# Optimization experiments

Measured on AMD Instinct MI355X. Metric: run time of the kernel, lower is better.

## Reference

```python
import jax, jax.numpy as jnp
from jax import lax

D_MODEL = 1024
BATCH = 4
SEQ = 8192
DEPTH = 1

N_META = 16
HEAD_DIM = 64
SB_HEADS = D_MODEL // (2 * HEAD_DIM)
RW_HEADS = D_MODEL // (2 * HEAD_DIM)
SB_WIDTH = SB_HEADS * HEAD_DIM
RW_WIDTH = RW_HEADS * HEAD_DIM
DECAY_LORA = 64
AAA_LORA = 64
GATE_LORA = 128
RW_SHIFT_WIDTH = 3 * RW_WIDTH + DECAY_LORA + AAA_LORA + GATE_LORA
P_IN = 3 * SB_WIDTH + RW_SHIFT_WIDTH + 2 * D_MODEL
D_FF = -(-8 * D_MODEL // (3 * 256)) * 256
Q_BLOCK = 128
RMS_EPS = 1e-6
GN_EPS = 64e-5


def rms_norm(x, g):
    xf = x.astype(jnp.float32)
    y = xf * lax.rsqrt(jnp.mean(xf * xf, axis=-1, keepdims=True) + RMS_EPS)
    return (y * g.astype(jnp.float32)).astype(x.dtype)


def token_shift(p, mu):
    prev = jnp.pad(p, ((0, 0), (1, 0), (0, 0)))[:, :-1]
    return p + mu * (prev - p)


def sb_block(q_blk, q_pos, k, v):
    T = k.shape[2]
    z = jnp.einsum('bhqd,bhsd->bhqs', q_blk, k).astype(jnp.float32) * (HEAD_DIM ** -0.5)
    visible = jnp.arange(T)[None, :] < q_pos[:, None]
    neg_log_1m_beta = jnp.where(visible, jax.nn.softplus(z), 0.0)
    between = lax.cumsum(neg_log_1m_beta, axis=3, reverse=True) - neg_log_1m_beta
    weights = jnp.where(visible, jnp.exp(jax.nn.log_sigmoid(z) - between), 0.0)
    return jnp.einsum('bhqs,bhsd->bhqd', weights.astype(v.dtype), v)


def stick_breaking_attention(q, k, v):
    B, T, _ = q.shape
    S = T - N_META
    nb = S // Q_BLOCK
    to_heads = lambda t: t.reshape(B, T, SB_HEADS, HEAD_DIM).transpose(0, 2, 1, 3)
    q, k, v = to_heads(q), to_heads(k), to_heads(v)
    lead = sb_block(q[:, :, :N_META], jnp.arange(N_META), k, v)
    qb = q[:, :, N_META:].reshape(B, SB_HEADS, nb, Q_BLOCK, HEAD_DIM).transpose(2, 0, 1, 3, 4)
    starts = N_META + Q_BLOCK * jnp.arange(nb)
    body = lambda args: sb_block(args[0], args[1] + jnp.arange(Q_BLOCK), k, v)
    out = lax.map(body, (qb, starts))
    out = out.transpose(1, 2, 0, 3, 4).reshape(B, SB_HEADS, S, HEAD_DIM)
    o = jnp.concatenate([lead, out], axis=2)
    return o.transpose(0, 2, 1, 3).reshape(B, T, SB_WIDTH)


def rwkv7_scan(r, decay, k, v, kk, a):
    B, T, H, N = r.shape

    def step(S, inp):
        r_t, w_t, k_t, v_t, kk_t, a_t = inp
        sa = jnp.einsum('bhvk,bhk->bhv', S, -kk_t)
        S = (S * w_t[:, :, None, :] + sa[..., None] * (kk_t * a_t)[:, :, None, :]
             + v_t[..., None] * k_t[:, :, None, :])
        y = jnp.einsum('bhvk,bhk->bhv', S, r_t)
        return S, y

    xs = tuple(jnp.moveaxis(t, 1, 0) for t in (r, decay, k, v, kk, a))
    S0 = jnp.zeros((B, H, N, N), jnp.float32)
    _, ys = lax.scan(step, S0, xs)
    return jnp.moveaxis(ys, 0, 1)


def rwkv7_time_mix(r, k, v, xw, xa, xg, decay_up, decay_base, aaa_up, aaa_base, gate_up,
                   k_k, k_a, r_k, ln_gain, ln_bias):
    B, T, _ = r.shape
    f32 = jnp.float32
    heads = lambda t: t.astype(f32).reshape(B, T, RW_HEADS, HEAD_DIM)
    w_log = -jax.nn.softplus(-(decay_base + jnp.tanh(xw) @ decay_up)) - 0.5
    decay = jnp.exp(-jnp.exp(w_log.astype(f32)))
    a = jax.nn.sigmoid(aaa_base + xa @ aaa_up)
    g = jax.nn.sigmoid(xg) @ gate_up
    kk = heads(k * k_k)
    kk = kk / jnp.maximum(jnp.sqrt(jnp.sum(kk * kk, axis=-1, keepdims=True)), 1e-12)
    k = k * (1.0 + (a - 1.0) * k_a)
    rh, kh, vh, ah = heads(r), heads(k), heads(v), heads(a)
    y = rwkv7_scan(rh, heads(decay), kh, vh, kk, ah)
    mu = jnp.mean(y, axis=-1, keepdims=True)
    var = jnp.mean(jnp.square(y - mu), axis=-1, keepdims=True)
    y = ((y - mu) * lax.rsqrt(var + GN_EPS)).reshape(B, T, RW_WIDTH)
    y = y * ln_gain.astype(f32) + ln_bias.astype(f32)
    bonus = jnp.sum(rh * kh * r_k.astype(f32), axis=-1, keepdims=True) * vh
    y = (y + bonus.reshape(B, T, RW_WIDTH)) * g.astype(f32)
    return y.astype(r.dtype)


def setup_inputs(seed: int = 0) -> dict:
    key = jax.random.key(seed)
    ks = jax.random.split(key, 26)
    nrm = lambda k, shape, s: jax.random.normal(k, shape, jnp.float32) * s
    L = DEPTH
    return {
        'x': nrm(ks[0], (BATCH, SEQ, D_MODEL), 1.0),
        'meta_tokens': nrm(ks[1], (N_META, D_MODEL), 1.0),
        'norm_mix_pre': 1.0 + nrm(ks[2], (L, D_MODEL), 0.05),
        'norm_mix_post': 1.0 + nrm(ks[3], (L, D_MODEL), 0.05),
        'w_in': nrm(ks[4], (L, D_MODEL, P_IN), D_MODEL ** -0.5),
        'rw_shift_mu': jax.random.uniform(ks[5], (L, RW_SHIFT_WIDTH), jnp.float32),
        'rw_decay_up': nrm(ks[6], (L, DECAY_LORA, RW_WIDTH), 0.5 * DECAY_LORA ** -0.5),
        'rw_decay_base': jax.random.uniform(ks[7], (L, RW_WIDTH), jnp.float32, -6.0, -1.0),
        'rw_aaa_up': nrm(ks[8], (L, AAA_LORA, RW_WIDTH), AAA_LORA ** -0.5),
        'rw_aaa_base': nrm(ks[9], (L, RW_WIDTH), 0.1),
        'rw_gate_up': nrm(ks[10], (L, GATE_LORA, RW_WIDTH), GATE_LORA ** -0.5),
        'rw_k_k': 0.85 + nrm(ks[11], (L, RW_WIDTH), 0.1),
        'rw_k_a': 1.0 + nrm(ks[12], (L, RW_WIDTH), 0.1),
        'rw_r_k': nrm(ks[13], (L, RW_HEADS, HEAD_DIM), 0.1),
        'rw_ln_gain': 1.0 + nrm(ks[14], (L, RW_WIDTH), 0.05),
        'rw_ln_bias': nrm(ks[15], (L, RW_WIDTH), 0.02),
        'w_branch_sb': nrm(ks[16], (L, SB_WIDTH, D_MODEL), SB_WIDTH ** -0.5),
        'w_branch_rw': nrm(ks[17], (L, RW_WIDTH, D_MODEL), RW_WIDTH ** -0.5),
        'w_out': nrm(ks[18], (L, D_MODEL, D_MODEL), D_MODEL ** -0.5),
        'norm_ffn_pre': 1.0 + nrm(ks[19], (L, D_MODEL), 0.05),
        'norm_ffn_post': 1.0 + nrm(ks[20], (L, D_MODEL), 0.05),
        'w_ffn_gate': nrm(ks[21], (L, D_MODEL, D_FF), D_MODEL ** -0.5),
        'w_ffn_up': nrm(ks[22], (L, D_MODEL, D_FF), D_MODEL ** -0.5),
        'w_ffn_down': nrm(ks[23], (L, D_FF, D_MODEL), D_FF ** -0.5),
    }


def reference(x, meta_tokens, norm_mix_pre, norm_mix_post, w_in, rw_shift_mu, rw_decay_up,
              rw_decay_base, rw_aaa_up, rw_aaa_base, rw_gate_up, rw_k_k, rw_k_a, rw_r_k,
              rw_ln_gain, rw_ln_bias, w_branch_sb, w_branch_rw, w_out, norm_ffn_pre,
              norm_ffn_post, w_ffn_gate, w_ffn_up, w_ffn_down):
    B = x.shape[0]
    meta = jnp.broadcast_to(meta_tokens[None].astype(x.dtype), (B, N_META, D_MODEL))
    h = jnp.concatenate([meta, x], axis=1)
    cut = [3 * SB_WIDTH, 3 * SB_WIDTH + RW_SHIFT_WIDTH, 3 * SB_WIDTH + RW_SHIFT_WIDTH + D_MODEL]
    rw_cut = [RW_WIDTH, 2 * RW_WIDTH, 3 * RW_WIDTH, 3 * RW_WIDTH + DECAY_LORA,
              3 * RW_WIDTH + DECAY_LORA + AAA_LORA]
    for l in range(DEPTH):
        u = rms_norm(h, norm_mix_pre[l]) @ w_in[l]
        u_sb, u_rw, gate_sb, gate_rw = jnp.split(u, cut, axis=-1)
        sq, sk, sv = jnp.split(u_sb, 3, axis=-1)
        o_sb = stick_breaking_attention(sq, sk, sv)
        u_rw = token_shift(u_rw, rw_shift_mu[l])
        rr, rk, rv, rxw, rxa, rxg = jnp.split(u_rw, rw_cut, axis=-1)
        o_rw = rwkv7_time_mix(rr, rk, rv, rxw, rxa, rxg, rw_decay_up[l], rw_decay_base[l],
                              rw_aaa_up[l], rw_aaa_base[l], rw_gate_up[l], rw_k_k[l], rw_k_a[l],
                              rw_r_k[l], rw_ln_gain[l], rw_ln_bias[l])
        merged = (jax.nn.sigmoid(gate_sb) * (o_sb @ w_branch_sb[l])
                  + jax.nn.sigmoid(gate_rw) * (o_rw @ w_branch_rw[l]))
        h = h + rms_norm(merged @ w_out[l], norm_mix_post[l])
        f = rms_norm(h, norm_ffn_pre[l])
        f = (jax.nn.silu(f @ w_ffn_gate[l]) * (f @ w_ffn_up[l])) @ w_ffn_down[l]
        h = h + rms_norm(f, norm_ffn_post[l])
    return h[:, N_META:]
```

## Files before the change

kernel.hip:

```cpp
#include <hip/hip_runtime.h>
#include <hip/hip_cooperative_groups.h>
#include <cstdio>
#include <cstdint>
#include <type_traits>
namespace cg = cooperative_groups;

#ifndef MULTI_LAUNCH
#define MULTI_LAUNCH 0
#endif

typedef unsigned short bf16_t;
typedef short bf16x8 __attribute__((ext_vector_type(8)));
typedef float f32x4 __attribute__((ext_vector_type(4)));
typedef float f32x2 __attribute__((ext_vector_type(2)));
typedef unsigned u32x2 __attribute__((ext_vector_type(2)));
typedef unsigned u32x4 __attribute__((ext_vector_type(4)));
typedef _Float16 h16x2 __attribute__((ext_vector_type(2)));
typedef _Float16 h16x4 __attribute__((ext_vector_type(4)));
typedef _Float16 h16x8 __attribute__((ext_vector_type(8)));

constexpr int D = 1024, NB = 4, SEQ = 8192, NMETA = 16, T = SEQ + NMETA, TP = 8320, MP = NB * TP, MS = NB * SEQ;
constexpr int PIN = 5376, DFF = 2816, NH = 8, RWS = 1792;
constexpr float RMS_EPS = 1e-6f, GN_EPS = 64e-5f;

// ... 191 lines not shown
            PG8_LDB(B1, 0, 1); PG8_STAGE(PG8_SB(0, 0), b2, voffB);
            PG8_BAR; PG8_WAIT_L(0); PG8_MMA(0, 1, At, B1); PG8_BAR;
            PG8_LDA(At, 0, 1); PG8_STAGE(PG8_SA(0, 0), a2, voffA);
            PG8_BAR; PG8_WAIT_L(0); PG8_MMA(1, 0, At, B0); PG8_BAR; PG8_SCHED;
            PG8_STAGE(PG8_SB(0, 1), b2 + hstep, voffB);
            PG8_WAIT_V(6); PG8_BAR; PG8_MMA(1, 1, At, B1); PG8_BAR;
            PG8_LDB(B0, 1, 0); PG8_SCHED; PG8_LDA(At, 1, 0); PG8_STAGE(PG8_SA(0, 1), a2 + hstep, voffA);
            PG8_WAIT_L(8); PG8_BAR; PG8_WAIT_L(0); PG8_MMA(0, 0, At, B0); PG8_BAR; PG8_SCHED;
            PG8_LDB(B1, 1, 1); PG8_STAGE(PG8_SB(1, 0), b3, voffB);
            PG8_BAR; PG8_WAIT_L(0); PG8_MMA(0, 1, At, B1); PG8_BAR;
            PG8_LDA(At, 1, 1); PG8_STAGE(PG8_SA(1, 0), a3, voffA);
            PG8_BAR; PG8_WAIT_L(0); PG8_MMA(1, 0, At, B0); PG8_BAR; PG8_SCHED;
            PG8_STAGE(PG8_SB(1, 1), b3 + hstep, voffB);
            PG8_WAIT_V(6); PG8_BAR; PG8_MMA(1, 1, At, B1); PG8_BAR;
        }
        {
            const int brow = cur.pm * BM, bcol = cur.pn * BM;
#pragma unroll
            for (int ai = 0; ai < 2; ++ai)
#pragma unroll
                for (int m = 0; m < 4; ++m) {
#pragma unroll
                    for (int bj = 0; bj < 2; ++bj)
                        E(brow + ai * HALF + wr * 64 + m * 16 + fr, bcol + bj * HALF + wc * 32, fq, acc[ai][bj][m][0], acc[ai][bj][m][1]);
                    asm volatile("" ::: "memory");
                }
        }
        if (!has_next) break;
#pragma unroll
        for (int a = 0; a < 2; ++a)
#pragma unroll
            for (int b = 0; b < 2; ++b)
#pragma unroll
                for (int m = 0; m < 4; ++m)
#pragma unroll
                    for (int n = 0; n < 2; ++n) acc[a][b][m][n] = (f32x4){0.f, 0.f, 0.f, 0.f};
        cur = nxt; cA = nA; cB = nB; ++ui;
    }
    PG8_WAIT_V(0);
    if (wr == 0) PG8_BAR;
    PG8_BAR;
#undef PG8_SA
#undef PG8_SB
#undef PG8_STAGE
#undef PG8_LDA
#undef PG8_LDB
#undef PG8_MMA
#undef PG8_WAIT_V
#undef PG8_WAIT_L
#undef PG8_BAR
#undef PG8_SCHED
}

struct EpiInProj {
    bf16_t* qkv; _Float16* urw; bf16_t* gates;
    __device__ __forceinline__ void one(int row, int col, const f32x4& v) const {
        if (col < 1536) {
            const int which = col >> 9, hc = col & 511, h = hc >> 6, d = hc & 63, b = row / TP, t = row - b * TP;
            const float s = which == 0 ? 0.125f : 1.0f;
            u32x2 w; w.x = pk_bf16(v[0] * s, v[1] * s); w.y = pk_bf16(v[2] * s, v[3] * s);
            *(u32x2*)(qkv + (size_t)which * (QKV_ONE / 2) + ((size_t)(b * NH + h) * TP + t) * 64 + d) = w;
        } else if (col < 3328) {
            h16x4 o; o[0] = (_Float16)v[0]; o[1] = (_Float16)v[1]; o[2] = (_Float16)v[2]; o[3] = (_Float16)v[3];
            *(h16x4*)(urw + (size_t)row * RWS + (col - 1536)) = o;
        } else {
            const int b = row / TP, t = row - b * TP;
            if (t >= NMETA && t < T) {
                u32x2 w; w.x = pk_bf16(sigmoidf_(v[0]), sigmoidf_(v[1])); w.y = pk_bf16(sigmoidf_(v[2]), sigmoidf_(v[3]));
                *(u32x2*)(gates + (size_t)(b * SEQ + t - NMETA) * 2048 + (col - 3328)) = w;
            }
        }
    }
    __device__ __forceinline__ void operator()(int row, int col32, int fq, const f32x4& v0, const f32x4& v1) const {
        if (col32 >= 1536 && col32 < 3072) {
            const int c = col32 - 1536, pos = (c & ~63) + fq * 16 + ((c & 63) >> 4) * 4;
            h16x8 o;
#pragma unroll
            for (int j = 0; j < 4; ++j) { o[j] = (_Float16)v0[j]; o[4 + j] = (_Float16)v1[j]; }
            *(h16x8*)(urw + (size_t)row * RWS + pos) = o;
        } else { one(row, col32 + 4 * fq, v0); one(row, col32 + 16 + 4 * fq, v1); }
    }
};
struct EpiBranch1 {
    float* t1; const bf16_t* gates;
    __device__ __forceinline__ void one(int row, int col, const f32x4& v) const {
        const u32x2 g = *(const u32x2*)(gates + (size_t)row * 2048 + col);
        f32x4 o; o[0] = v[0] * __uint_as_float(g.x << 16); o[1] = v[1] * __uint_as_float(g.x & 0xffff0000u); o[2] = v[2] * __uint_as_float(g.y << 16); o[3] = v[3] * __uint_as_float(g.y & 0xffff0000u);
        *(f32x4*)(t1 + (size_t)row * D + col) = o;
    }
    __device__ __forceinline__ void operator()(int row, int col32, int fq, const f32x4& v0, const f32x4& v1) const { one(row, col32 + 4 * fq, v0); one(row, col32 + 16 + 4 * fq, v1); }
};
struct EpiBranch2 {
    const float* t1; const bf16_t* gates; bf16_t* m;
    __device__ __forceinline__ void one(int row, int col, const f32x4& v) const {
        const u32x2 g = *(const u32x2*)(gates + (size_t)row * 2048 + 1024 + col);
        const f32x4 a = *(const f32x4*)(t1 + (size_t)row * D + col);
        f32x4 o; o[0] = a[0] + v[0] * __uint_as_float(g.x << 16); o[1] = a[1] + v[1] * __uint_as_float(g.x & 0xffff0000u); o[2] = a[2] + v[2] * __uint_as_float(g.y << 16); o[3] = a[3] + v[3] * __uint_as_float(g.y & 0xffff0000u);
        u32x2 w; w.x = pk_bf16(o[0], o[1]); w.y = pk_bf16(o[2], o[3]);
        *(u32x2*)(m + (size_t)row * D + col) = w;
    }
    __device__ __forceinline__ void operator()(int row, int col32, int fq, const f32x4& v0, const f32x4& v1) const { one(row, col32 + 4 * fq, v0); one(row, col32 + 16 + 4 * fq, v1); }
};
struct EpiF32 {
    float* o;
    __device__ __forceinline__ void operator()(int row, int col32, int fq, const f32x4& v0, const f32x4& v1) const {
        *(f32x4*)(o + (size_t)row * D + col32 + 4 * fq) = v0; *(f32x4*)(o + (size_t)row * D + col32 + 16 + 4 * fq) = v1;
    }
};
struct EpiGU {
    bf16_t* act;
    __device__ __forceinline__ void operator()(int row, int col32, int fq, const f32x4& v0, const f32x4& v1) const {
        float o[4];
#pragma unroll
        for (int j = 0; j < 4; ++j) o[j] = v0[j] * sigmoidf_(v0[j]) * v1[j];
        u32x2 w; w.x = pk_bf16(o[0], o[1]); w.y = pk_bf16(o[2], o[3]);
        *(u32x2*)(act + (size_t)row * DFF + (col32 >> 5) * 16 + 4 * fq) = w;
    }
};

__device__ __forceinline__ void transpose_tile(const float* __restrict__ src, int K, int N, bf16_t* __restrict__ dst, int ldd, int koff, int mode, int tile) {
    float* scr = (float*)smem;
    const int ntn = N / 128, kb = tile / ntn, nb = tile % ntn, k0 = kb * 64, n0 = nb * 128, tid = threadIdx.x;
    f32x4 v[4];
#pragma unroll
    for (int i = 0; i < 4; ++i) { const int idx = tid + 512 * i, kk = idx >> 5, n4 = idx & 31; v[i] = *(const f32x4*)(src + (size_t)(k0 + kk) * N + n0 + n4 * 4); }
#pragma unroll
    for (int i = 0; i < 4; ++i) { const int idx = tid + 512 * i, kk = idx >> 5, n4 = idx & 31;
#pragma unroll
        for (int c = 0; c < 4; ++c) scr[kk * 129 + n4 * 4 + c] = v[i][c]; }
    __syncthreads();
#pragma unroll
    for (int i = 0; i < 2; ++i) {
        const int o = tid + 512 * i, n = o >> 3, kc = (o & 7) * 8;
        u32x4 w;
        w.x = pk_bf16(scr[(kc + 0) * 129 + n], scr[(kc + 1) * 129 + n]); w.y = pk_bf16(scr[(kc + 2) * 129 + n], scr[(kc + 3) * 129 + n]);
        w.z = pk_bf16(scr[(kc + 4) * 129 + n], scr[(kc + 5) * 129 + n]); w.w = pk_bf16(scr[(kc + 6) * 129 + n], scr[(kc + 7) * 129 + n]);
        const int f = n0 + n;
        const int drow = mode == 0 ? f : ((f >> 4) * 32 + (mode == 2 ? 16 : 0) + (f & 15));
        *(u32x4*)(dst + (size_t)drow * ldd + koff + k0 + kc) = w;
    }
    __syncthreads();
}

__device__ __forceinline__ void phase0(const Params& p) {
    unsigned char* ws = p.ws;
    if (blockIdx.x == 0 && threadIdx.x < 64) ((unsigned*)(ws + WS_CTL))[threadIdx.x] = 0u;
    constexpr int J0 = 16 * 42, J1 = 8 * 8, J3 = 16 * 8, J4 = 16 * 22, J6 = 44 * 8, J7 = 4, J9 = 8;
    constexpr int NT = J0 + 2 * J1 + J3 + 2 * J4 + J6 + 2 * J7 + J9;
    constexpr int NR = MP / 32;
    for (int it = blockIdx.x; it < NT + NR; it += gridDim.x) {
        if (it >= NR) {
            int r = it - NR;
            if (r < J0) { transpose_tile(p.in[4], D, PIN, (bf16_t*)(ws + WS_WIN), D, 0, 0, r); continue; } r -= J0;
            if (r < J1) { transpose_tile(p.in[16], 512, D, (bf16_t*)(ws + WS_WSB), 512, 0, 0, r); continue; } r -= J1;
            if (r < J1) { transpose_tile(p.in[17], 512, D, (bf16_t*)(ws + WS_WRW), 512, 0, 0, r); continue; } r -= J1;
            if (r < J3) { transpose_tile(p.in[18], D, D, (bf16_t*)(ws + WS_WOUT), D, 0, 0, r); continue; } r -= J3;
            if (r < J4) { transpose_tile(p.in[21], D, DFF, (bf16_t*)(ws + WS_WGU), D, 0, 1, r); continue; } r -= J4;
            if (r < J4) { transpose_tile(p.in[22], D, DFF, (bf16_t*)(ws + WS_WGU), D, 0, 2, r); continue; } r -= J4;
            if (r < J6) { transpose_tile(p.in[23], DFF, D, (bf16_t*)(ws + WS_WD), DFF, 0, 0, r); continue; } r -= J6;
            if (r < J7) { transpose_tile(p.in[6], 64, 512, (bf16_t*)(ws + WS_WL), 256, 0, 0, r); continue; } r -= J7;
            if (r < J7) { transpose_tile(p.in[8], 64, 512, (bf16_t*)(ws + WS_WL), 256, 64, 0, r); continue; } r -= J7;
            transpose_tile(p.in[10], 128, 512, (bf16_t*)(ws + WS_WL), 256, 128, 0, r);
        } else {
            const int lane = threadIdx.x & 63, row0 = it * 32 + (threadIdx.x >> 6) * 4;
            f32x4 v[4][4];
#pragma unroll
            for (int r = 0; r < 4; ++r) {
                const int row = row0 + r, b = row / TP, t = row - b * TP;
                const float* src = t < NMETA ? p.in[1] + (size_t)t * D : p.in[0] + ((size_t)b * SEQ + (t < T ? t - NMETA : 0)) * D;
#pragma unroll
                for (int j = 0; j < 4; ++j) v[r][j] = *(const f32x4*)(src + 4 * lane + 256 * j);
            }
            f32x4 g[4];
#pragma unroll
            for (int j = 0; j < 4; ++j) g[j] = *(const f32x4*)(p.in[2] + 4 * lane + 256 * j);
#pragma unroll
            for (int r = 0; r < 4; ++r) {
                const int row = row0 + r, b = row / TP, t = row - b * TP;
                float ss = 0.f;
// ... 261 lines not shown
                    ckk += (float)pk[e] * kk2; cbk += (float)pb[e] * kk2;
                    if (odd) f[3][e] = (1.0f - (float)pw[e]) * kk2;
                }
            }
            ckk += dppf<0xB1>(ckk); cbk += dppf<0xB1>(cbk); ckk += dppf<0x4E>(ckk); cbk += dppf<0x4E>(cbk); ckk += dppf<0x141>(ckk); cbk += dppf<0x141>(cbk);
#pragma unroll
            for (int a = 0; a < 5; ++a) {
                f32x4 lo, hi;
#pragma unroll
                for (int e = 0; e < 4; ++e) { lo[e] = f[a][e]; hi[e] = f[a][4 + e]; }
                if (a == 1) { lo = 1.0f - lo; hi = 1.0f - hi; }
                if (a == 4) { lo = -lo; hi = -hi; }
                *(f32x4*)(buf + a * SC_ARR + i * 8) = lo; *(f32x4*)(buf + a * SC_ARR + i * 8 + 4) = hi;
            }
            const h16x2 v2 = __builtin_bit_cast(h16x2, rv);
            f32x2 vf; vf[0] = (float)v2[0]; vf[1] = (float)v2[1];
            *(f32x2*)(buf + SC_VOFF + (i >> 3) * 16 + (i & 7) * 2) = vf;
            if (odd && (i & 7) == 0) { f32x2 cf; cf[0] = ckk; cf[1] = cbk; *(f32x2*)(buf + SC_COFF + (i >> 4) * 2) = cf; }
        };
        auto yout = [&](int c) {
            const float* yb = (const float*)(smem + SC_YOFF + (c & 1) * SC_YBUF);
            const f32x2 v = *(const f32x2*)(yb + (i >> 3) * 16 + (i & 7) * 2);
            *(unsigned*)(Y + hb + (size_t)(c * SC_TC + (i >> 3)) * 64 + vr0 + (i & 7) * 2) = pk_bf16(v[0], v[1]);
        };
        issue(0); commit(0); issue(1);
        __syncthreads();
        for (int c = 0; c < SC_NC; ++c) {
            if (c > 0) yout(c - 1);
            if (c + 1 < SC_NC) commit((c + 1) & 1);
            if (c + 2 < SC_NC) issue(c + 2);
            __syncthreads();
        }
        yout(SC_NC - 1);
    } else {
        const int rl = wave * 4 + (lane >> 4), sub = lane & 15;
        const bool odd_lane = lane & 1; const int yoff = (lane & 1) * 16 + rl;
        f32x4 S = {0.f, 0.f, 0.f, 0.f};
        __syncthreads();
        for (int c = 0; c < SC_NC; ++c) {
            const float* buf = (const float*)(smem + (c & 1) * SC_BUF);
            float* yb = (float*)(smem + SC_YOFF + (c & 1) * SC_YBUF);
            const float* bp = buf + sub * 4;
#define SC_LD(arr, s) (*(const f32x4*)(bp + (arr) * SC_ARR + (s) * 64))
            f32x4 r1 = SC_LD(0, 0), w1 = SC_LD(1, 0), k1 = SC_LD(2, 0), q1 = SC_LD(3, 0), n1 = SC_LD(4, 0);
            f32x4 r2 = SC_LD(0, 1), w2 = SC_LD(1, 1), k2 = SC_LD(2, 1), g2 = SC_LD(3, 1), n2 = SC_LD(4, 1);
            float v1 = buf[SC_VOFF + rl], v2 = buf[SC_VOFF + 16 + rl];
            f32x2 cf = *(const f32x2*)(buf + SC_COFF);
#pragma unroll
            for (int pr = 0; pr < SC_TC / 2; ++pr) {
                const int sn = 2 * pr + 2;
                const f32x4 r1n = SC_LD(0, sn), w1n = SC_LD(1, sn), k1n = SC_LD(2, sn), q1n = SC_LD(3, sn), n1n = SC_LD(4, sn);
                const f32x4 r2n = SC_LD(0, sn + 1), w2n = SC_LD(1, sn + 1), k2n = SC_LD(2, sn + 1), g2n = SC_LD(3, sn + 1), n2n = SC_LD(4, sn + 1);
                const float v1n = buf[SC_VOFF + sn * 16 + rl], v2n = buf[SC_VOFF + (sn + 1) * 16 + rl];
                const f32x2 cfn = *(const f32x2*)(buf + SC_COFF + (pr + 1) * 2);
                __builtin_amdgcn_sched_barrier(0x7);
                float d1 = dot4(S, q1), e2 = dot4(S, g2);
                const f32x4 t1 = S * w1 + v1 * k1;
                reduce16x2(d1, e2);
                const float d2 = e2 + v1 * cf[0] - d1 * cf[1];
                const f32x4 S1 = t1 + d1 * n1;
                const f32x4 S2 = (S1 * w2 + v2 * k2) + d2 * n2;
                float y1 = dot4(S1, r1), y2 = dot4(S2, r2);
                y1 += dppf<0xB1>(y1); y2 += dppf<0xB1>(y2);
                float yz = odd_lane ? y2 : y1;
                yz += dppf<0x122>(yz); yz += dppf<0x124>(yz); yz += dppf<0x128>(yz);
                yb[(2 * pr) * 16 + yoff] = yz;
                S = S2;
                r1 = r1n; w1 = w1n; k1 = k1n; q1 = q1n; n1 = n1n; r2 = r2n; w2 = w2n; k2 = k2n; g2 = g2n; n2 = n2n; v1 = v1n; v2 = v2n; cf = cfn;
            }
#undef SC_LD
            __syncthreads();
        }
    }
}

constexpr int KLD = 72;
__device__ __forceinline__ void attn_unit(const Params& p, int unit) {
    unsigned char* ws = p.ws;
    const int qt = unit % 65, bh = unit / 65, b = bh >> 3, h = bh & 7;
    const int tid = threadIdx.x, wave = tid >> 6, lane = tid & 63, fr = lane & 15, fq = lane >> 4;
    const bf16_t* Q = (const bf16_t*)(ws + R_QKV) + (size_t)bh * TP * 64;
    const bf16_t* Kg = Q + QKV_ONE / 2;
    const bf16_t* Vg = Q + QKV_ONE;
    bf16_t* Ks = (bf16_t*)smem;
    bf16_t* Vt = Ks + 64 * KLD;
    volatile int* flags = (volatile int*)(smem + 2 * 64 * KLD * 2);
    const int t0 = qt * 128, tq = t0 + wave * 16 + fr;
    bf16x8 qf[2];
    qf[0] = *(const bf16x8*)(Q + (size_t)tq * 64 + fq * 8);
    qf[1] = *(const bf16x8*)(Q + (size_t)tq * 64 + 32 + fq * 8);
    float qs = 0.f;
#pragma unroll
    for (int s = 0; s < 2; ++s)
#pragma unroll
        for (int e = 0; e < 8; ++e) { const float f = bf2f((unsigned short)qf[s][e]); qs += f * f; }
    qs += __shfl_xor(qs, 16); qs += __shfl_xor(qs, 32);
    const f32x4 km4 = *(const f32x4*)((const float*)(ws + WS_CTL) + 16 + bh * 4);
    const float kmax = sqrtf(fmaxf(fmaxf(km4[0], km4[1]), fmaxf(km4[2], km4[3])));
    const float zb = sqrtf(qs) * kmax * 1.0001f + 88.0f;
    float Arow = 0.f;
    f32x4 O[4];
#pragma unroll
    for (int nd = 0; nd < 4; ++nd) O[nd] = (f32x4){0.f, 0.f, 0.f, 0.f};
    for (int kb = qt * 2 + 1; kb >= 0; --kb) {
        const bool done = __all(Arow > zb);
        if (lane == 0) flags[wave] = done ? 1 : 0;
        __syncthreads();
        int alld = 1;
#pragma unroll
        for (int w = 0; w < 8; ++w) alld &= flags[w];
        if (alld) break;
        {
            const int key = tid >> 3, dc = (tid & 7) * 8;
            const u32x4 kvv = *(const u32x4*)(Kg + (size_t)(kb * 64 + key) * 64 + dc);
            const u32x4 vvv = *(const u32x4*)(Vg + (size_t)(kb * 64 + key) * 64 + dc);
            *(u32x4*)(Ks + key * KLD + dc) = kvv;
#pragma unroll
            for (int e = 0; e < 4; ++e) { Vt[(dc + 2 * e) * KLD + key] = (bf16_t)(vvv[e] & 0xffffu); Vt[(dc + 2 * e + 1) * KLD + key] = (bf16_t)(vvv[e] >> 16); }
        }
        __syncthreads();
        f32x4 z[4];
#pragma unroll
        for (int n = 0; n < 4; ++n) {
            z[n] = (f32x4){0.f, 0.f, 0.f, 0.f};
#pragma unroll
            for (int s = 0; s < 2; ++s) {
                const bf16x8 kf = *(const bf16x8*)(Ks + (n * 16 + fr) * KLD + s * 32 + fq * 8);
                z[n] = __builtin_amdgcn_mfma_f32_16x16x32_bf16(kf, qf[s], z[n], 0, 0, 0);
            }
        }
        float sp[4][4], lt[4], ex[4], sg[4];
#pragma unroll
        for (int n = 0; n < 4; ++n) {
#pragma unroll
            for (int j = 0; j < 4; ++j) { const int s = kb * 64 + n * 16 + fq * 4 + j; sp[n][j] = s < tq ? softplusf_(z[n][j]) : 0.f; }
            sp[n][2] += sp[n][3]; sp[n][1] += sp[n][2]; sp[n][0] += sp[n][1];
            lt[n] = sp[n][0];
            const float a = __shfl_xor(lt[n], 16), pr = lt[n] + a, c = __shfl_xor(pr, 32);
            ex[n] = fq == 3 ? 0.f : (fq == 2 ? a : (fq == 1 ? c : a + c));
            sg[n] = pr + c;
        }
        float nsuf[4]; nsuf[3] = 0.f; nsuf[2] = sg[3]; nsuf[1] = nsuf[2] + sg[2]; nsuf[0] = nsuf[1] + sg[1];
        float wgt[4][4];
#pragma unroll
        for (int n = 0; n < 4; ++n)
#pragma unroll
            for (int j = 0; j < 4; ++j) {
                const int s = kb * 64 + n * 16 + fq * 4 + j;
                const float C = Arow + nsuf[n] + ex[n] + sp[n][j];
                wgt[n][j] = s < tq ? __expf(z[n][j] - C) : 0.f;
            }
        Arow += nsuf[0] + sg[0];
#pragma unroll
        for (int ks = 0; ks < 2; ++ks) {
            u32x4 pw; pw.x = pk_bf16(wgt[2 * ks][0], wgt[2 * ks][1]); pw.y = pk_bf16(wgt[2 * ks][2], wgt[2 * ks][3]);
            pw.z = pk_bf16(wgt[2 * ks + 1][0], wgt[2 * ks + 1][1]); pw.w = pk_bf16(wgt[2 * ks + 1][2], wgt[2 * ks + 1][3]);
            const bf16x8 pf = __builtin_bit_cast(bf16x8, pw);
#pragma unroll
            for (int nd = 0; nd < 4; ++nd) {
                u32x4 vw;
                const u32x2 v0 = *(const u32x2*)(Vt + (nd * 16 + fr) * KLD + (2 * ks) * 16 + fq * 4);
                const u32x2 v1 = *(const u32x2*)(Vt + (nd * 16 + fr) * KLD + (2 * ks + 1) * 16 + fq * 4);
                vw.x = v0.x; vw.y = v0.y; vw.z = v1.x; vw.w = v1.y;
                O[nd] = __builtin_amdgcn_mfma_f32_16x16x32_bf16(pf, __builtin_bit_cast(bf16x8, vw), O[nd], 0, 0, 0);
            }
        }
    }
    __syncthreads();
    bf16_t* osb = (bf16_t*)(ws + O_OSB);
#pragma unroll
    for (int j = 0; j < 4; ++j) {
        const int t = t0 + wave * 16 + fq * 4 + j;
        if (t >= NMETA && t < T) {
#pragma unroll
            for (int nd = 0; nd < 4; ++nd) osb[(size_t)(b * SEQ + t - NMETA) * 512 + h * 64 + nd * 16 + fr] = (bf16_t)(pk_bf16(O[nd][j], 0.f) & 0xffffu);
        }
    }
}

constexpr int N_SCAN = 128, N_ATTN = 32 * 65;
__device__ __forceinline__ void sub_barrier(unsigned* ctr, unsigned target, bool arrive) {
    asm volatile("s_waitcnt vmcnt(0)" ::: "memory");
    __syncthreads();
    if (threadIdx.x == 0) {
        if (arrive) { __builtin_amdgcn_fence(__ATOMIC_RELEASE, "agent"); asm volatile("s_waitcnt vmcnt(0)" ::: "memory"); (void)xb_add(ctr, 1u); }
        unsigned sp = 0u;
        while (xb_ld(ctr) < target) { __builtin_amdgcn_s_sleep(2); if (++sp > (1u << 22)) break; }
        __builtin_amdgcn_fence(__ATOMIC_ACQUIRE, "agent");
        asm volatile("s_waitcnt vmcnt(0)" ::: "memory");
    }
    __syncthreads();
}
__device__ __forceinline__ void phase3(const Params& p) {
    unsigned char* ws = p.ws;
    unsigned* ctl = (unsigned*)(ws + WS_CTL);
    const int nother = (int)gridDim.x - N_SCAN;
    if ((int)blockIdx.x < N_SCAN) {
        scan_unit(p, blockIdx.x);
    } else {
        EpiInProj epi{(bf16_t*)(ws + R_QKV), (_Float16*)(ws + R_URW), (bf16_t*)p.out};
        gemm_phase((const bf16_t*)(ws + O_A0), (const bf16_t*)(ws + WS_WIN), D, MP / BM, 14, epi, nother, (int)blockIdx.x - N_SCAN, 6, 7);
        sub_barrier(ctl + 256, (unsigned)nother, true);
        for (int it = (int)blockIdx.x - N_SCAN; it < 128; it += nother) phase2_kmax(p, it);
        sub_barrier(ctl + 320, (unsigned)nother, true);
    }
    sub_barrier(ctl + 320, (unsigned)nother, false);
    volatile int* slot = (volatile int*)(smem + 131072 - 16);
    for (;;) {
        __syncthreads();
        if (threadIdx.x == 0) *slot = (int)atomicAdd(ctl, 1u);
        __syncthreads();
        const int u = *slot;
        if (u >= N_ATTN) break;
        attn_unit(p, u);
    }
}

__device__ __forceinline__ void phase3c(const Params& p) {
    unsigned char* ws = p.ws;
    const _Float16* SI = (const _Float16*)(ws + R_SI);
    constexpr size_t SIE = (size_t)MP * 512;
    const bf16_t* Y = (const bf16_t*)(ws + O_Y);
    const bf16_t* G = (const bf16_t*)(ws + R_G);
    bf16_t* orw = (bf16_t*)(ws + O_ORW);
    const int tid = threadIdx.x, sub = tid & 15;
    constexpr int U = 4;
    for (int it = blockIdx.x; it < 32 * 64; it += gridDim.x) {
        const int bh = it >> 6, c4 = it & 63, b = bh >> 3, h = bh & 7;
        const int c = h * 64 + sub * 4;
        const f32x4 gain = *(const f32x4*)(p.in[14] + c), bias = *(const f32x4*)(p.in[15] + c), rk = *(const f32x4*)(p.in[13] + c);
        u32x2 yb2[U]; f32x4 y[U]; h16x4 r4[U], k4[U], v4[U]; u32x2 g2[U];
#pragma unroll
        for (int u = 0; u < U; ++u) {
            const int t = NMETA + (c4 * U + u) * 32 + (tid >> 4);
            const size_t base = ((size_t)bh * TP + t) * 64 + sub * 4;
            const size_t pbase = ((size_t)bh * TP + t) * 64 + (sub & 3) * 16 + (sub >> 2) * 4;
            yb2[u] = *(const u32x2*)(Y + base);
            r4[u] = *(const h16x4*)(SI + SI_R * SIE + pbase); k4[u] = *(const h16x4*)(SI + SI_K * SIE + pbase); v4[u] = *(const h16x4*)(SI + SI_V * SIE + base);
            g2[u] = *(const u32x2*)(G + pbase);
        }
#pragma unroll
        for (int u = 0; u < U; ++u) {
            const int t = NMETA + (c4 * U + u) * 32 + (tid >> 4);
            y[u][0] = __uint_as_float(yb2[u].x << 16); y[u][1] = __uint_as_float(yb2[u].x & 0xffff0000u); y[u][2] = __uint_as_float(yb2[u].y << 16); y[u][3] = __uint_as_float(yb2[u].y & 0xffff0000u);
            const float mean = reduce16((y[u][0] + y[u][1]) + (y[u][2] + y[u][3])) * (1.0f / 64.0f);
            const f32x4 dy = y[u] - mean;
            const float var = reduce16((dy[0] * dy[0] + dy[1] * dy[1]) + (dy[2] * dy[2] + dy[3] * dy[3])) * (1.0f / 64.0f);
            const float rs = rsqrtf(var + GN_EPS);
            float bs = 0.f;
#pragma unroll
            for (int j = 0; j < 4; ++j) bs += (float)r4[u][j] * (float)k4[u][j] * rk[j];
            bs = reduce16(bs);
            const float gg[4] = {__uint_as_float(g2[u].x << 16), __uint_as_float(g2[u].x & 0xffff0000u), __uint_as_float(g2[u].y << 16), __uint_as_float(g2[u].y & 0xffff0000u)};
            float o[4];
#pragma unroll
            for (int j = 0; j < 4; ++j) o[j] = (dy[j] * rs * gain[j] + bias[j] + bs * (float)v4[u][j]) * gg[j];
            u32x2 w; w.x = pk_bf16(o[0], o[1]); w.y = pk_bf16(o[2], o[3]);
            *(u32x2*)(orw + (size_t)(b * SEQ + t - NMETA) * 512 + c) = w;
        }
    }
}

__device__ __forceinline__ void phase4(const Params& p) {
    unsigned char* ws = p.ws;
    EpiBranch1 e1{(float*)(ws + O_T1), (const bf16_t*)p.out};
    EpiBranch2 e2{(const float*)(ws + O_T1), (const bf16_t*)p.out, (bf16_t*)(ws + O_M)};
    gemm_phase((const bf16_t*)(ws + O_OSB), (const bf16_t*)(ws + WS_WSB), 512, MS / BM, D / BM, e1);
    gemm_phase((const bf16_t*)(ws + O_ORW), (const bf16_t*)(ws + WS_WRW), 512, MS / BM, D / BM, e2);
}
__device__ __forceinline__ void phase5(const Params& p) {
    unsigned char* ws = p.ws;
    EpiF32 e{(float*)(ws + O_P)};
    gemm_phase((const bf16_t*)(ws + O_M), (const bf16_t*)(ws + WS_WOUT), D, MS / BM, D / BM, e);
}
__device__ __forceinline__ void phase6(const Params& p) {
    unsigned char* ws = p.ws;
    const int lane = threadIdx.x & 63;
    f32x4 g1[4], g2[4];
#pragma unroll
    for (int j = 0; j < 4; ++j) { g1[j] = *(const f32x4*)(p.in[3] + 4 * lane + 256 * j); g2[j] = *(const f32x4*)(p.in[19] + 4 * lane + 256 * j); }
    for (int it = blockIdx.x; it < MS / 16; it += gridDim.x) {
        const int row0 = it * 16 + (threadIdx.x >> 6) * 2;
        f32x4 v[2][4], x[2][4];
#pragma unroll
        for (int r = 0; r < 2; ++r)
#pragma unroll
            for (int j = 0; j < 4; ++j) {
                v[r][j] = *(const f32x4*)((const float*)(ws + O_P) + (size_t)(row0 + r) * D + 4 * lane + 256 * j);
                x[r][j] = *(const f32x4*)(p.in[0] + (size_t)(row0 + r) * D + 4 * lane + 256 * j);
            }
#pragma unroll
        for (int r = 0; r < 2; ++r) {
            const int row = row0 + r;
            float ss = 0.f;
#pragma unroll
            for (int j = 0; j < 4; ++j) ss += (v[r][j][0] * v[r][j][0] + v[r][j][1] * v[r][j][1]) + (v[r][j][2] * v[r][j][2] + v[r][j][3] * v[r][j][3]);
            const float rs = rsqrtf(wave_sum(ss) * (1.0f / D) + RMS_EPS);
            float s2 = 0.f;
#pragma unroll
            for (int j = 0; j < 4; ++j) {
                v[r][j] = x[r][j] + v[r][j] * rs * g1[j];
                *(f32x4*)(p.out + (size_t)row * D + 4 * lane + 256 * j) = v[r][j];
                s2 += (v[r][j][0] * v[r][j][0] + v[r][j][1] * v[r][j][1]) + (v[r][j][2] * v[r][j][2] + v[r][j][3] * v[r][j][3]);
            }
            const float rs2 = rsqrtf(wave_sum(s2) * (1.0f / D) + RMS_EPS);
            bf16_t* fr_ = (bf16_t*)(ws + O_F) + (size_t)row * D;
#pragma unroll
            for (int j = 0; j < 4; ++j) {
                u32x2 w; w.x = pk_bf16(v[r][j][0] * rs2 * g2[j][0], v[r][j][1] * rs2 * g2[j][1]); w.y = pk_bf16(v[r][j][2] * rs2 * g2[j][2], v[r][j][3] * rs2 * g2[j][3]);
                *(u32x2*)(fr_ + 4 * lane + 256 * j) = w;
            }
        }
    }
}
__device__ __forceinline__ void phase7(const Params& p) {
    unsigned char* ws = p.ws;
    EpiGU e{(bf16_t*)(ws + O_ACT)};
    gemm_phase((const bf16_t*)(ws + O_F), (const bf16_t*)(ws + WS_WGU), D, MS / BM, 2 * DFF / BM, e);
}
__device__ __forceinline__ void phase8(const Params& p) {
    unsigned char* ws = p.ws;
    EpiF32 e{(float*)(ws + O_DN)};
    gemm_phase((const bf16_t*)(ws + O_ACT), (const bf16_t*)(ws + WS_WD), DFF, MS / BM, D / BM, e);
}
__device__ __forceinline__ void phase9(const Params& p) {
    unsigned char* ws = p.ws;
    const int lane = threadIdx.x & 63;
    f32x4 g[4];
#pragma unroll
    for (int j = 0; j < 4; ++j) g[j] = *(const f32x4*)(p.in[20] + 4 * lane + 256 * j);
    for (int it = blockIdx.x; it < MS / 16; it += gridDim.x) {
        const int row0 = it * 16 + (threadIdx.x >> 6) * 2;
        f32x4 v[2][4], h1[2][4];
#pragma unroll
        for (int r = 0; r < 2; ++r)
#pragma unroll
            for (int j = 0; j < 4; ++j) {
                v[r][j] = *(const f32x4*)((const float*)(ws + O_DN) + (size_t)(row0 + r) * D + 4 * lane + 256 * j);
                h1[r][j] = *(const f32x4*)(p.out + (size_t)(row0 + r) * D + 4 * lane + 256 * j);
            }
#pragma unroll
        for (int r = 0; r < 2; ++r) {
            float ss = 0.f;
#pragma unroll
            for (int j = 0; j < 4; ++j) ss += (v[r][j][0] * v[r][j][0] + v[r][j][1] * v[r][j][1]) + (v[r][j][2] * v[r][j][2] + v[r][j][3] * v[r][j][3]);
            const float rs = rsqrtf(wave_sum(ss) * (1.0f / D) + RMS_EPS);
#pragma unroll
            for (int j = 0; j < 4; ++j) *(f32x4*)(p.out + (size_t)(row0 + r) * D + 4 * lane + 256 * j) = h1[r][j] + v[r][j] * rs * g[j];
        }
// ... 69 lines not shown
```

Baseline: 2.075 ms.

## Double-buffer K/V tiles in attention with two-wave-group split; store branch temp in bf16

The stick-breaking attention loop now double-buffers K/V tiles in shared memory, prefetching the next tile into registers while the current one is consumed, and splits the waves into two halves that work on adjacent key blocks. The per-iteration barrier becomes a single raw s_barrier after an LDS waitcnt, so the global-load latency overlaps compute. Separately, the branch-1 GEMM intermediate is stored as bf16 instead of fp32, halving its write and read traffic at the cost of extra rounding before the sum. The wave-half split changes the order of the per-row cumulative decay, which risks correctness and early-exit behaviour.

```diff
diff --git a/kernel.hip b/kernel.hip
--- a/kernel.hip
+++ b/kernel.hip
@@ -297,19 +297,21 @@
     }
 };
 struct EpiBranch1 {
-    float* t1; const bf16_t* gates;
+    bf16_t* t1; const bf16_t* gates;
     __device__ __forceinline__ void one(int row, int col, const f32x4& v) const {
         const u32x2 g = *(const u32x2*)(gates + (size_t)row * 2048 + col);
         f32x4 o; o[0] = v[0] * __uint_as_float(g.x << 16); o[1] = v[1] * __uint_as_float(g.x & 0xffff0000u); o[2] = v[2] * __uint_as_float(g.y << 16); o[3] = v[3] * __uint_as_float(g.y & 0xffff0000u);
-        *(f32x4*)(t1 + (size_t)row * D + col) = o;
+        u32x2 w; w.x = pk_bf16(o[0], o[1]); w.y = pk_bf16(o[2], o[3]);
+        *(u32x2*)(t1 + (size_t)row * D + col) = w;
     }
     __device__ __forceinline__ void operator()(int row, int col32, int fq, const f32x4& v0, const f32x4& v1) const { one(row, col32 + 4 * fq, v0); one(row, col32 + 16 + 4 * fq, v1); }
 };
 struct EpiBranch2 {
-    const float* t1; const bf16_t* gates; bf16_t* m;
+    const bf16_t* t1; const bf16_t* gates; bf16_t* m;
     __device__ __forceinline__ void one(int row, int col, const f32x4& v) const {
         const u32x2 g = *(const u32x2*)(gates + (size_t)row * 2048 + 1024 + col);
-        const f32x4 a = *(const f32x4*)(t1 + (size_t)row * D + col);
+        const u32x2 ta = *(const u32x2*)(t1 + (size_t)row * D + col);
+        const f32x4 a = {__uint_as_float(ta.x << 16), __uint_as_float(ta.x & 0xffff0000u), __uint_as_float(ta.y << 16), __uint_as_float(ta.y & 0xffff0000u)};
         f32x4 o; o[0] = a[0] + v[0] * __uint_as_float(g.x << 16); o[1] = a[1] + v[1] * __uint_as_float(g.x & 0xffff0000u); o[2] = a[2] + v[2] * __uint_as_float(g.y << 16); o[3] = a[3] + v[3] * __uint_as_float(g.y & 0xffff0000u);
         u32x2 w; w.x = pk_bf16(o[0], o[1]); w.y = pk_bf16(o[2], o[3]);
         *(u32x2*)(m + (size_t)row * D + col) = w;
@@ -737,9 +739,9 @@
     const bf16_t* Q = (const bf16_t*)(ws + R_QKV) + (size_t)bh * TP * 64;
     const bf16_t* Kg = Q + QKV_ONE / 2;
     const bf16_t* Vg = Q + QKV_ONE;
-    bf16_t* Ks = (bf16_t*)smem;
-    bf16_t* Vt = Ks + 64 * KLD;
-    volatile int* flags = (volatile int*)(smem + 2 * 64 * KLD * 2);
+    bf16_t* slots = (bf16_t*)smem;
+    constexpr int SLOT = 2 * 64 * KLD;
+    volatile int* flags = (volatile int*)(smem + 2 * SLOT * 2);
     const int t0 = qt * 128, tq = t0 + wave * 16 + fr;
     bf16x8 qf[2];
     qf[0] = *(const bf16x8*)(Q + (size_t)tq * 64 + fq * 8);
@@ -757,23 +759,41 @@
     f32x4 O[4];
 #pragma unroll
     for (int nd = 0; nd < 4; ++nd) O[nd] = (f32x4){0.f, 0.f, 0.f, 0.f};
-    for (int kb = qt * 2 + 1; kb >= 0; --kb) {
-        const bool done = __all(Arow > zb);
+    const int key = tid >> 3, dc = (tid & 7) * 8, half = wave >> 2;
+    auto tile_store = [&](int blk, const u32x4& kv, const u32x4& vv) {
+        bf16_t* Ks_ = slots + (blk & 1) * SLOT; bf16_t* Vt_ = Ks_ + 64 * KLD;
+        *(u32x4*)(Ks_ + key * KLD + dc) = kv;
+#pragma unroll
+        for (int e = 0; e < 4; ++e) { Vt_[(dc + 2 * e) * KLD + key] = (bf16_t)(vv[e] & 0xffffu); Vt_[(dc + 2 * e + 1) * KLD + key] = (bf16_t)(vv[e] >> 16); }
+    };
+    const int ktop = qt * 2 + 1;
+    {
+        const u32x4 k0 = *(const u32x4*)(Kg + (size_t)(ktop * 64 + key) * 64 + dc), v0 = *(const u32x4*)(Vg + (size_t)(ktop * 64 + key) * 64 + dc);
+        __syncthreads();
+        tile_store(ktop, k0, v0);
+    }
+    u32x4 kvv = *(const u32x4*)(Kg + (size_t)((ktop - 1) * 64 + key) * 64 + dc);
+    u32x4 vvv = *(const u32x4*)(Vg + (size_t)((ktop - 1) * 64 + key) * 64 + dc);
+    for (int kt = ktop; kt >= 0; --kt) {
+        const int kb = kt - 1 + half;
+        const bool done = __all(Arow > zb) || kb < 0;
         if (lane == 0) flags[wave] = done ? 1 : 0;
         __syncthreads();
         int alld = 1;
 #pragma unroll
         for (int w = 0; w < 8; ++w) alld &= flags[w];
         if (alld) break;
-        {
-            const int key = tid >> 3, dc = (tid & 7) * 8;
-            const u32x4 kvv = *(const u32x4*)(Kg + (size_t)(kb * 64 + key) * 64 + dc);
-            const u32x4 vvv = *(const u32x4*)(Vg + (size_t)(kb * 64 + key) * 64 + dc);
-            *(u32x4*)(Ks + key * KLD + dc) = kvv;
-#pragma unroll
-            for (int e = 0; e < 4; ++e) { Vt[(dc + 2 * e) * KLD + key] = (bf16_t)(vvv[e] & 0xffffu); Vt[(dc + 2 * e + 1) * KLD + key] = (bf16_t)(vvv[e] >> 16); }
-        }
-        __syncthreads();
+        if (kt >= 1) {
+            tile_store(kt - 1, kvv, vvv);
+            if (kt >= 2) {
+                kvv = *(const u32x4*)(Kg + (size_t)((kt - 2) * 64 + key) * 64 + dc);
+                vvv = *(const u32x4*)(Vg + (size_t)((kt - 2) * 64 + key) * 64 + dc);
+            }
+        }
+        asm volatile("s_waitcnt lgkmcnt(0)" ::: "memory");
+        __builtin_amdgcn_s_barrier();
+        if (kb < 0) continue;
+        const bf16_t* Ks = slots + (kb & 1) * SLOT; const bf16_t* Vt = Ks + 64 * KLD;
         f32x4 z[4];
 #pragma unroll
         for (int n = 0; n < 4; ++n) {
@@ -918,8 +938,8 @@
 
 __device__ __forceinline__ void phase4(const Params& p) {
     unsigned char* ws = p.ws;
-    EpiBranch1 e1{(float*)(ws + O_T1), (const bf16_t*)p.out};
-    EpiBranch2 e2{(const float*)(ws + O_T1), (const bf16_t*)p.out, (bf16_t*)(ws + O_M)};
+    EpiBranch1 e1{(bf16_t*)(ws + O_T1), (const bf16_t*)p.out};
+    EpiBranch2 e2{(const bf16_t*)(ws + O_T1), (const bf16_t*)p.out, (bf16_t*)(ws + O_M)};
     gemm_phase((const bf16_t*)(ws + O_OSB), (const bf16_t*)(ws + WS_WSB), 512, MS / BM, D / BM, e1);
     gemm_phase((const bf16_t*)(ws + O_ORW), (const bf16_t*)(ws + WS_WRW), 512, MS / BM, D / BM, e2);
 }
```

After: 2.031 ms. 2.1% less time.
